# Kernel tuning notes

Hardware: AMD Instinct MI355X
Metric: run time of the kernel (lower is better)

Reference implementation:

```python
import math
import jax, jax.numpy as jnp
from jax import lax
import numpy as np

D_MODEL = 2048
BATCH = 32
SEQ = 256
DEPTH = 4
DEC_BATCH = 4
DEC_SEQ = 4096
PAST_LEN = 512

GRID_W = 64
POOL_GROUPS = 4
POOL_WIDTH = 1024
POOL_GROUP_DIM = POOL_WIDTH // POOL_GROUPS
POOL_WINDOWS = (2, 4, 8, 16)
DIFF_HEADS = 8
DIFF_QK_DIM = 64
DIFF_V_DIM = 128
DIFF_QK_WIDTH = DIFF_HEADS * 2 * DIFF_QK_DIM
DIFF_WIDTH = DIFF_HEADS * DIFF_V_DIM
NA_HEADS = 8
NA_HEAD_DIM = 128
NA_WIDTH = NA_HEADS * NA_HEAD_DIM
NA_WIN_R = 8
NA_WIN_C = 16
NA_KEY_COLS = 2 * NA_WIN_C
SGU_GROUPS = 4
SGU_WIDTH = 1024
SGU_CHUNK = 128
MIX_WIDTH = POOL_WIDTH + DIFF_WIDTH
EVEN_SPLITS = (POOL_WIDTH, POOL_WIDTH, DIFF_QK_WIDTH, DIFF_QK_WIDTH, DIFF_WIDTH, DIFF_WIDTH)
ODD_SPLITS = (NA_WIDTH, NA_WIDTH, NA_WIDTH, NA_WIDTH, SGU_WIDTH, SGU_WIDTH, SGU_WIDTH)
EVEN_IN = sum(EVEN_SPLITS)
ODD_IN = sum(ODD_SPLITS)
QUERY_BLOCK = 128
ROPE_BASE = 10000.0
ROPE_AXIS_DIM = DIFF_QK_DIM // 2
LN_EPS = 1e-5
NEG_INF = -1e30
DEEPNORM_ALPHA = (2 * DEPTH) ** 0.25
DEEPNORM_BETA = (8 * DEPTH) ** -0.25


def split_cols(x, sizes):
    idx = [int(i) for i in np.cumsum(sizes)[:-1]]
    return jnp.split(x, idx, axis=-1)


def layer_norm(x, g, b=None):
    xf = x.astype(jnp.float32)
    mu = jnp.mean(xf, -1, keepdims=True)
    var = jnp.mean(jnp.square(xf - mu), -1, keepdims=True)
    y = ((xf - mu) * lax.rsqrt(var + LN_EPS)).astype(x.dtype) * g
    return y if b is None else y + b


def rms_norm(x, g):
    xf = x.astype(jnp.float32)
    y = xf * lax.rsqrt(jnp.mean(jnp.square(xf), -1, keepdims=True) + LN_EPS)
    return y.astype(x.dtype) * g


def ada_params(cond, w_mod, b_mod):
    m = jax.nn.silu(cond) @ w_mod + b_mod
    return jnp.split(m, 3, axis=-1)


def _rotate(x, ang):
    cos = jnp.cos(ang).astype(x.dtype)
    sin = jnp.sin(ang).astype(x.dtype)
    x1, x2 = jnp.split(x, 2, axis=-1)
    return jnp.concatenate([x1 * cos - x2 * sin, x1 * sin + x2 * cos], axis=-1)


def rope_2d(x):
    L = x.shape[2]
    t = jnp.arange(L)
    row = (t // GRID_W).astype(jnp.float32)[:, None]
    col = (t % GRID_W).astype(jnp.float32)[:, None]
    inv = 1.0 / (ROPE_BASE ** (jnp.arange(0, ROPE_AXIS_DIM, 2, dtype=jnp.float32) / ROPE_AXIS_DIM))
    xr, xc = jnp.split(x, 2, axis=-1)
    return jnp.concatenate([_rotate(xr, row * inv), _rotate(xc, col * inv)], axis=-1)


def map_query_blocks(fn, *qs):
    b, h, L, _ = qs[0].shape
    nb = L // QUERY_BLOCK
    blocks = tuple(jnp.moveaxis(q.reshape(b, h, nb, QUERY_BLOCK, q.shape[-1]), 2, 0) for q in qs)
    out = lax.map(fn, blocks)
    return jnp.moveaxis(out, 0, 2).reshape(b, h, L, out.shape[-1])


def softmax_attention(q, k, v):
    scale = q.shape[-1] ** -0.5

    def block(qs):
        (qb,) = qs
        s = jnp.einsum('bhqd,bhkd->bhqk', qb, k).astype(jnp.float32) * scale
        p = jax.nn.softmax(s, axis=-1).astype(v.dtype)
        return jnp.einsum('bhqk,bhkd->bhqd', p, v)

    return map_query_blocks(block, q)


def diff_attention(q1, q2, k1, k2, v, lam):
    scale = DIFF_QK_DIM ** -0.5

    def block(qs):
        qb1, qb2 = qs
        s1 = jnp.einsum('bhqd,bhkd->bhqk', qb1, k1).astype(jnp.float32) * scale
        s2 = jnp.einsum('bhqd,bhkd->bhqk', qb2, k2).astype(jnp.float32) * scale
        p = jax.nn.softmax(s1, axis=-1) - lam * jax.nn.softmax(s2, axis=-1)
        return jnp.einsum('bhqk,bhkd->bhqd', p.astype(v.dtype), v)

    return map_query_blocks(block, q1, q2)


def _na_column_tables():
    ncb = GRID_W // NA_WIN_C
    blk = np.arange(ncb)
    qcol = blk[:, None] * NA_WIN_C + np.arange(NA_WIN_C)[None, :]
    kstart = np.clip(blk * NA_WIN_C - NA_WIN_C // 2, 0, GRID_W - NA_KEY_COLS)
    kcol = kstart[:, None] + np.arange(NA_KEY_COLS)[None, :]
    cstart = np.clip(qcol - NA_WIN_C // 2, 0, GRID_W - NA_WIN_C)
    valid = (kcol[:, None, :] >= cstart[:, :, None]) & (kcol[:, None, :] < cstart[:, :, None] + NA_WIN_C)
    dc = np.clip(kcol[:, None, :] - qcol[:, :, None] + NA_WIN_C - 1, 0, 2 * NA_WIN_C - 2)
    return kcol, valid, dc


def neighborhood_attention(q, k, v, ck, cv, rpb):
    B, H, L, d = q.shape
    rows = L // GRID_W
    win_r = min(NA_WIN_R, rows)
    ncb = GRID_W // NA_WIN_C
    kcol, valid, dc = _na_column_tables()
    nloc = win_r * NA_KEY_COLS
    kg = k.reshape(B, H, rows, GRID_W, d)
    vg = v.reshape(B, H, rows, GRID_W, v.shape[-1])
    qg = jnp.moveaxis(q.reshape(B, H, rows, ncb, NA_WIN_C, d), 2, 0)
    mask = jnp.asarray(np.broadcast_to(valid[:, :, None, :], (ncb, NA_WIN_C, win_r, NA_KEY_COLS)).reshape(ncb, NA_WIN_C, nloc))
    rpb_cols = rpb[:, :, dc]
    scale = d ** -0.5

    def row_step(args):
        r, qr = args
        rs = jnp.clip(r - win_r // 2, 0, rows - win_r)
        kr = lax.dynamic_slice_in_dim(kg, rs, win_r, axis=2)
        vr = lax.dynamic_slice_in_dim(vg, rs, win_r, axis=2)
        kb = jnp.moveaxis(kr[:, :, :, kcol, :], 2, 3).reshape(B, H, ncb, nloc, d)
        vb = jnp.moveaxis(vr[:, :, :, kcol, :], 2, 3).reshape(B, H, ncb, nloc, vr.shape[-1])
        dr = rs + jnp.arange(win_r) - r + NA_WIN_R - 1
        bias = jnp.transpose(rpb_cols[:, dr], (0, 2, 3, 1, 4)).reshape(H, ncb, NA_WIN_C, nloc)
        s_loc = jnp.einsum('bhnqd,bhnkd->bhnqk', qr, kb).astype(jnp.float32) * scale + bias.astype(jnp.float32)
        s_loc = jnp.where(mask, s_loc, NEG_INF)
        s_ctx = jnp.einsum('bhnqd,bhpd->bhnqp', qr, ck).astype(jnp.float32) * scale
        p = jax.nn.softmax(jnp.concatenate([s_loc, s_ctx], axis=-1), axis=-1).astype(v.dtype)
        return (jnp.einsum('bhnqk,bhnkd->bhnqd', p[..., :nloc], vb)
                + jnp.einsum('bhnqp,bhpd->bhnqd', p[..., nloc:], cv))

    out = lax.map(row_step, (jnp.arange(rows), qg))
    return jnp.moveaxis(out, 0, 2).reshape(B, H, L, out.shape[-1])


def multi_scale_pool(x, w_pool, pool_scale):
    B, L, C = x.shape
    xf = x.reshape(B, L, POOL_GROUPS, POOL_GROUP_DIM).astype(jnp.float32)
    cs = jnp.concatenate([jnp.zeros_like(xf[:, :1]), jnp.cumsum(xf, axis=1)], axis=1)
    t = jnp.arange(L)[:, None]
    half = jnp.asarray(POOL_WINDOWS)[None, :] // 2
    lo = jnp.clip(t - half, 0, L)
    hi = jnp.clip(t + half, 0, L)
    g = jnp.arange(POOL_GROUPS)[None, :]
    win_sum = cs[:, hi, g] - cs[:, lo, g]
    cnt = (hi - lo).astype(jnp.float32)[None, :, :, None]
    pooled = (win_sum / cnt - xf).astype(x.dtype)
    mixed = jnp.einsum('blgc,gcd->blgd', pooled, w_pool)
    return mixed.reshape(B, L, C) * pool_scale


def spatial_gating(u, v, ln_g, w_s, b_s):
    B, L, C = v.shape
    n = L // SGU_CHUNK
    vn = layer_norm(v, ln_g).reshape(B, n, SGU_CHUNK, SGU_GROUPS, C // SGU_GROUPS)
    s = jnp.einsum('gij,bnjgc->bnigc', w_s, vn) + jnp.transpose(b_s)[:, :, None]
    return u * s.reshape(B, L, C)


def even_branch(h, w_in, pool_w, pool_scale, diff_lam, diff_subln, layer_idx, ctx_k=None, ctx_v=None):
    B, L, _ = h.shape
    a_in, a_gate, q, k, v, b_gate = split_cols(h @ w_in, EVEN_SPLITS)
    ya = multi_scale_pool(a_in, pool_w, pool_scale) * jax.nn.silu(a_gate)
    q = q.reshape(B, L, DIFF_HEADS, 2, DIFF_QK_DIM).transpose(0, 2, 1, 3, 4)
    k = k.reshape(B, L, DIFF_HEADS, 2, DIFF_QK_DIM).transpose(0, 2, 1, 3, 4)
    v = v.reshape(B, L, DIFF_HEADS, DIFF_V_DIM).transpose(0, 2, 1, 3)
    q1, q2, k1, k2 = q[:, :, :, 0], q[:, :, :, 1], k[:, :, :, 0], k[:, :, :, 1]
    lam_init = 0.8 - 0.6 * math.exp(-0.3 * layer_idx)
    lam = (jnp.exp(jnp.sum(diff_lam[0] * diff_lam[1]).astype(jnp.float32))
           - jnp.exp(jnp.sum(diff_lam[2] * diff_lam[3]).astype(jnp.float32)) + lam_init)
    if ctx_k is None:
        new_k, new_v = jnp.concatenate([k1, k2], axis=-1), v
        kk1, kk2, vv = k1, k2, v
    else:
        new_k = new_v = None
        q1, q2 = rope_2d(q1), rope_2d(q2)
        kk1 = jnp.concatenate([rope_2d(k1), ctx_k[..., :DIFF_QK_DIM]], axis=2)
        kk2 = jnp.concatenate([rope_2d(k2), ctx_k[..., DIFF_QK_DIM:]], axis=2)
        vv = jnp.concatenate([v, ctx_v], axis=2)
    o = diff_attention(q1, q2, kk1, kk2, vv, lam)
    o = rms_norm(o, diff_subln) * (1.0 - lam_init)
    yb = o.transpose(0, 2, 1, 3).reshape(B, L, DIFF_WIDTH) * jax.nn.silu(b_gate)
    return jnp.concatenate([ya, yb], axis=-1), new_k, new_v


def odd_branch(h, w_in, rpb, sgu_ln, sgu_w, sgu_b, ctx_k=None, ctx_v=None):
    B, L, _ = h.shape
    q, k, v, c_gate, u, vs, d_gate = split_cols(h @ w_in, ODD_SPLITS)
    q, k, v = (t.reshape(B, L, NA_HEADS, NA_HEAD_DIM).transpose(0, 2, 1, 3) for t in (q, k, v))
    if ctx_k is None:
        new_k, new_v = k, v
        o = softmax_attention(q, k, v)
    else:
        new_k = new_v = None
        o = neighborhood_attention(q, k, v, ctx_k, ctx_v, rpb)
    yc = o.transpose(0, 2, 1, 3).reshape(B, L, NA_WIDTH) * jax.nn.silu(c_gate)
    yd = spatial_gating(u, vs, sgu_ln, sgu_w, sgu_b) * jax.nn.silu(d_gate)
    return jnp.concatenate([yc, yd], axis=-1), new_k, new_v


def setup_inputs(seed: int = 0) -> dict:
    key = jax.random.key(seed)
    ks = iter(jax.random.split(key, 64))

    def nrm(shape, s):
        return jax.random.normal(next(ks), shape, jnp.float32) * s

    d = {}
    d["x_prompt"] = nrm((BATCH, SEQ, D_MODEL), 1.0)
    d["x_sample"] = nrm((DEC_BATCH, DEC_SEQ, D_MODEL), 1.0)
    for l in range(DEPTH):
        if l % 2 == 0:
# ... rest of the reference not shown
```

## Files before the change

kernel.hip:

```cpp
#include <hip/hip_runtime.h>
#include <hip/hip_cooperative_groups.h>
#include <cstdio>
namespace cg = cooperative_groups;

#define DI __device__ __forceinline__
typedef unsigned short u16;
typedef unsigned int u32;
using bf16x8 = __attribute__((ext_vector_type(8))) short;
using f32x4 = __attribute__((ext_vector_type(4))) float;
using f32x16 = __attribute__((ext_vector_type(16))) float;
using u32x4 = __attribute__((ext_vector_type(4))) unsigned;
using u32x2 = __attribute__((ext_vector_type(2))) unsigned;
typedef __bf16 bf2_t __attribute__((ext_vector_type(2)));
typedef float f2_t __attribute__((ext_vector_type(2)));

#ifndef MULTI
#define MULTI 0
#endif
#ifndef REP0
#define REP0 1
#endif
#ifndef REP1
#define REP1 1
#endif
#ifndef ZERO_MASK
#define ZERO_MASK 0
#endif

constexpr int T_ALL = 24576, TP = 8192, DM = 2048;
constexpr float LOG2E = 1.4426950408889634f;
constexpr float ALPHA = 1.6817928305074290f;
constexpr float LN_EPS = 1e-5f;
constexpr int LDS_BYTES = 76288;
constexpr int NPHASE = 18;

constexpr size_t SZ_WIN_E = (size_t)6144 * 2048 * 2, SZ_WIN_O = (size_t)7168 * 2048 * 2;
constexpr size_t WS_WINT = 0;
constexpr size_t WS_WOUTT = WS_WINT + 2 * SZ_WIN_E + 2 * SZ_WIN_O;
constexpr size_t WS_POOLWT = WS_WOUTT + (size_t)4 * 2048 * 2048 * 2;
constexpr size_t WS_SGUW = WS_POOLWT + (size_t)2 * 4 * 256 * 256 * 2;
constexpr size_t WS_CK = WS_SGUW + (size_t)2 * 4 * 128 * 128 * 2;
constexpr size_t WS_CVT = WS_CK + (size_t)4 * 4194304;
constexpr size_t WS_MOD = WS_CVT + (size_t)4 * 4194304;
constexpr size_t WS_ROPE = WS_MOD + (size_t)4 * 5 * 6144 * 4;
constexpr size_t WS_H = WS_ROPE + 8192;
constexpr size_t WS_PROJ = WS_H + (size_t)T_ALL * 2048 * 2;
constexpr size_t WS_VT = WS_PROJ + (size_t)T_ALL * 7168 * 2;
constexpr size_t WS_END = WS_VT + (size_t)T_ALL * 1024 * 2;

struct Params {
  const float* in[52];
  float* out;
  unsigned char* ws;
  int ph_lo, ph_hi;
};

DI size_t ws_wint(int l) { return WS_WINT + (size_t)(l >> 1) * (SZ_WIN_E + SZ_WIN_O) + ((l & 1) ? SZ_WIN_E : 0); }

DI u32 pk2(float a, float b) { f2_t v = {a, b}; bf2_t r = __builtin_convertvector(v, bf2_t); return __builtin_bit_cast(u32, r); }
DI float bflo(u32 w) { return __uint_as_float(w << 16); }
DI float bfhi(u32 w) { return __uint_as_float(w & 0xffff0000u); }
DI float bf1(u16 w) { return __uint_as_float(((u32)w) << 16); }
DI float ex2(float x) { return __builtin_amdgcn_exp2f(x); }
DI float silu(float x) { return x / (1.f + __expf(-x)); }
DI f32x4 mfma16(bf16x8 a, bf16x8 b, f32x4 c) { return __builtin_amdgcn_mfma_f32_16x16x32_bf16(a, b, c, 0, 0, 0); }
DI f32x16 mfma32(bf16x8 a, bf16x8 b, f32x16 c) { return __builtin_amdgcn_mfma_f32_32x32x16_bf16(a, b, c, 0, 0, 0); }
DI bf16x8 ld8(const u16* p) { return *reinterpret_cast<const bf16x8*>(p); }
DI int opq(int x) { asm volatile("" : "+v"(x)); return x; }
#define TIDX opq((int)threadIdx.x)

DI void tr_tile(const float* __restrict__ src, size_t ld_src, u16* __restrict__ dst, size_t ld_dst, float* sT) {
  const int tid = TIDX;
  const int r = tid >> 4, c4 = (tid & 15) * 4;
#pragma unroll
  for (int i = 0; i < 4; ++i) {
    float4 v = *reinterpret_cast<const float4*>(src + (size_t)(r + 16 * i) * ld_src + c4);
    float* d = sT + (r + 16 * i) * 65 + c4;
    d[0] = v.x; d[1] = v.y; d[2] = v.z; d[3] = v.w;
  }
  __syncthreads();
  const int n = tid >> 2, ks = (tid & 3) * 16;
  u32 w[8];
#pragma unroll
  for (int j = 0; j < 8; ++j) w[j] = pk2(sT[(ks + 2 * j) * 65 + n], sT[(ks + 2 * j + 1) * 65 + n]);
  u32x4* o = reinterpret_cast<u32x4*>(dst + (size_t)n * ld_dst + ks);
  o[0] = u32x4{w[0], w[1], w[2], w[3]};
  o[1] = u32x4{w[4], w[5], w[6], w[7]};
  __syncthreads();
}

DI void cvt8(const float* __restrict__ src, u16* __restrict__ dst) {
  float4 a = *reinterpret_cast<const float4*>(src);
  float4 b = *reinterpret_cast<const float4*>(src + 4);
  *reinterpret_cast<u32x4*>(dst) = u32x4{pk2(a.x, a.y), pk2(a.z, a.w), pk2(b.x, b.y), pk2(b.z, b.w)};
}

DI void mod_item(const Params& p, int i, unsigned char* lds) {
  const int tid = TIDX;
  const int l = i / 96, n0 = (i % 96) * 64;
  float* sS = reinterpret_cast<float*>(lds);
  float* red = sS + 5 * 2048;
  const float* c = p.in[10];
  const float* cctx = p.in[11];
  for (int e = tid; e < 5 * 2048; e += 256) {
    int v = e >> 11, k = e & 2047;
    float x = (v == 0) ? cctx[k] : c[(v - 1) * 2048 + k];
    sS[e] = silu(x);
  }
  __syncthreads();
  const int kk = tid >> 4, c4 = (tid & 15) * 4;
  const float* W = p.in[12 + 10 * l] + n0 + c4;
  f32x4 acc[5];
#pragma unroll
  for (int v = 0; v < 5; ++v) acc[v] = f32x4{0.f, 0.f, 0.f, 0.f};
#pragma unroll 8
  for (int k = kk; k < 2048; k += 16) {
    float4 w = *reinterpret_cast<const float4*>(W + (size_t)k * 6144);
#pragma unroll
    for (int v = 0; v < 5; ++v) {
      float s = sS[v * 2048 + k];
      acc[v][0] += s * w.x; acc[v][1] += s * w.y; acc[v][2] += s * w.z; acc[v][3] += s * w.w;
    }
  }
#pragma unroll
  for (int v = 0; v < 5; ++v)
#pragma unroll
    for (int q = 0; q < 4; ++q) red[(kk * 5 + v) * 64 + c4 + q] = acc[v][q];
  __syncthreads();
  for (int t2 = tid; t2 < 320; t2 += 256) {
    int v = t2 >> 6, n = t2 & 63;
    float s = 0.f;
#pragma unroll
    for (int k2 = 0; k2 < 16; ++k2) s += red[(k2 * 5 + v) * 64 + n];
    float* mod = reinterpret_cast<float*>(p.ws + WS_MOD);
    mod[(size_t)(l * 5 + v) * 6144 + n0 + n] = s + p.in[13 + 10 * l][n0 + n];
  }
  __syncthreads();
}

DI void phase_prep(const Params& p, unsigned char* lds) {
  constexpr int N_MOD = 384, N_TRWIN = 13312, N_TRWOUT = 4096, N_TRPOOL = 128, N_SGU = 64, N_CK = 4096, N_CV = 2048;
  constexpr int TOTAL = N_MOD + N_TRWIN + N_TRWOUT + N_TRPOOL + N_SGU + N_CK + N_CV + 1;
  const int tid = TIDX;
  float* sT = reinterpret_cast<float*>(lds);
  for (int it = blockIdx.x; it < TOTAL; it += gridDim.x) {
    int i = it;
    if (i < N_MOD) { mod_item(p, i, lds); continue; }
    i -= N_MOD;
    if (i < N_TRWIN) {
      int l, base;
      if (i < 3072) { l = 0; base = 0; } else if (i < 6656) { l = 1; base = 3072; } else if (i < 9728) { l = 2; base = 6656; } else { l = 3; base = 9728; }
      i -= base;
      const int N = (l & 1) ? 7168 : 6144, nN = N / 64;
      const int kt = i / nN, nt = i % nN;
      tr_tile(p.in[14 + 10 * l] + (size_t)kt * 64 * N + nt * 64, N,
              reinterpret_cast<u16*>(p.ws + ws_wint(l)) + (size_t)nt * 64 * 2048 + kt * 64, 2048, sT);
      continue;
    }
    i -= N_TRWIN;
    if (i < N_TRWOUT) {
      const int l = i >> 10, r = i & 1023, kt = r >> 5, nt = r & 31;
      tr_tile(p.in[15 + 10 * l] + (size_t)kt * 64 * 2048 + nt * 64, 2048,
              reinterpret_cast<u16*>(p.ws + WS_WOUTT) + (size_t)l * 2048 * 2048 + (size_t)nt * 64 * 2048 + kt * 64, 2048, sT);
      continue;
    }
    i -= N_TRWOUT;
    if (i < N_TRPOOL) {
      const int e = i >> 6, r = i & 63, g = r >> 4, t = r & 15, kt = t >> 2, nt = t & 3;
      tr_tile(p.in[18 + 20 * e] + (size_t)g * 65536 + kt * 64 * 256 + nt * 64, 256,
              reinterpret_cast<u16*>(p.ws + WS_POOLWT) + (size_t)e * 262144 + g * 65536 + nt * 64 * 256 + kt * 64, 256, sT);
      continue;
    }
    i -= N_TRPOOL;
    if (i < N_SGU) {
      const int e = i >> 5, ch = i & 31;
      const size_t off = (size_t)ch * 2048 + tid * 8;
      cvt8(p.in[30 + 20 * e] + off, reinterpret_cast<u16*>(p.ws + WS_SGUW) + (size_t)e * 65536 + off);
      continue;
    }
    i -= N_SGU;
    if (i < N_CK) {
      const int l = i >> 10, ch = i & 1023;
      const size_t off = (size_t)ch * 2048 + tid * 8;
      cvt8(p.in[2 + 2 * l] + off, reinterpret_cast<u16*>(p.ws + WS_CK) + (size_t)l * 2097152 + off);
      continue;
    }
    i -= N_CK;
    if (i < N_CV) {
      const int l = i >> 9, r = i & 511, bh = r >> 4, t = r & 15, kt = t >> 1, nt = t & 1;
      tr_tile(p.in[3 + 2 * l] + (size_t)bh * 65536 + kt * 64 * 128 + nt * 64, 128,
              reinterpret_cast<u16*>(p.ws + WS_CVT) + (size_t)l * 2097152 + (size_t)bh * 65536 + nt * 64 * 512 + kt * 64, 512, sT);
      continue;
    }
    {
      float* rc = reinterpret_cast<float*>(p.ws + WS_ROPE);
      for (int e = tid; e < 1024; e += 256) {
        int pos = e >> 4, fi = e & 15;
        float inv = 1.0f / powf(10000.0f, (float)(2 * fi) / 32.0f);
        float ang = (float)pos * inv;
        rc[e] = cosf(ang);
        rc[1024 + e] = sinf(ang);
      }
    }
  }
}

DI void phase_mod0(const Params& p) {
  const int tid = TIDX;
  const float* mod = reinterpret_cast<const float*>(p.ws + WS_MOD);
  u16* H = reinterpret_cast<u16*>(p.ws + WS_H);
  for (int it = blockIdx.x; it < T_ALL / 4; it += gridDim.x) {
#pragma unroll
    for (int rr = 0; rr < 4; ++rr) {
      const int row = it * 4 + rr;
      const int cond = row < TP ? 0 : 1 + ((row - TP) >> 12);
      const float* src = row < TP ? p.in[0] + (size_t)row * 2048 : p.in[1] + (size_t)(row - TP) * 2048;
      const int e = tid * 8;
      const float* sh = mod + (size_t)cond * 6144 + e;
      float4 a = *reinterpret_cast<const float4*>(src + e), b = *reinterpret_cast<const float4*>(src + e + 4);
      float4 s0 = *reinterpret_cast<const float4*>(sh), s1 = *reinterpret_cast<const float4*>(sh + 4);
      float4 c0 = *reinterpret_cast<const float4*>(sh + 2048), c1 = *reinterpret_cast<const float4*>(sh + 2052);
      u32x4 o = {pk2(a.x * (1.f + c0.x) + s0.x, a.y * (1.f + c0.y) + s0.y), pk2(a.z * (1.f + c0.z) + s0.z, a.w * (1.f + c0.w) + s0.w),
                 pk2(b.x * (1.f + c1.x) + s1.x, b.y * (1.f + c1.y) + s1.y), pk2(b.z * (1.f + c1.z) + s1.z, b.w * (1.f + c1.w) + s1.w)};
      *reinterpret_cast<u32x4*>(H + (size_t)row * 2048 + e) = o;
    }
  }
}

enum { G_IN_EVEN = 0, G_IN_ODD = 1, G_OUT = 2 };

template <bool TR>
DI void gemm_tile(const u16* ga, const u16* gb, u16* sA, u16* sB, int tid, int wr, int wc, int fr, int fo0, int fo1, f32x4 (&acc)[4][4]) {
  constexpr int K = 2048;
#pragma unroll
  for (int a = 0; a < 4; ++a)
#pragma unroll
    for (int b = 0; b < 4; ++b) acc[a][b] = f32x4{0.f, 0.f, 0.f, 0.f};
#define GSTAGE(B_, KT_)                                                                                                   \
  _Pragma("unroll") for (int i = 0; i < 4; ++i) {                                                                         \
    __builtin_amdgcn_global_load_lds((const unsigned*)(ga + (size_t)i * 32 * K + (KT_) * 64),                             \
                                     (unsigned*)(sA + (B_) * 8192 + i * 2048 + tid * 8), 16, 0, 0);                       \
    __builtin_amdgcn_global_load_lds((const unsigned*)(gb + (size_t)i * 32 * K + (KT_) * 64),                             \
                                     (unsigned*)(sB + (B_) * 8192 + i * 2048 + tid * 8), 16, 0, 0);                       \
  }
  GSTAGE(0, 0)
  asm volatile("s_waitcnt vmcnt(0)" ::: "memory");
  __syncthreads();
  for (int kt = 0; kt < K / 64; ++kt) {
    const int buf = kt & 1;
    if (kt + 1 < K / 64) { GSTAGE(buf ^ 1, kt + 1) }
    const u16* cA = sA + buf * 8192 + (wr * 64 + fr) * 64;
    const u16* cB = sB + buf * 8192 + (wc * 64 + fr) * 64;
#pragma unroll
    for (int ks = 0; ks < 2; ++ks) {
      const int fo = ks ? fo1 : fo0;
      bf16x8 af[4], bfr[4];
#pragma unroll
      for (int m = 0; m < 4; ++m) af[m] = ld8(cA + m * 1024 + fo);
#pragma unroll
      for (int n = 0; n < 4; ++n) bfr[n] = ld8(cB + n * 1024 + fo);
#pragma unroll
      for (int m = 0; m < 4; ++m)
#pragma unroll
        for (int n = 0; n < 4; ++n) acc[m][n] = TR ? mfma16(bfr[n], af[m], acc[m][n]) : mfma16(af[m], bfr[n], acc[m][n]);
    }
    asm volatile("s_waitcnt vmcnt(0)" ::: "memory");
    __syncthreads();
  }
#undef GSTAGE
}

template <int MODE>
DI void gemm_phase(const Params& p, int l, unsigned char* lds) {
  constexpr int K = 2048;
  constexpr int N = (MODE == G_OUT) ? 2048 : (MODE == G_IN_EVEN ? 6144 : 7168);
  constexpr int NC = (MODE == G_IN_EVEN) ? 6144 : 7168;
  constexpr int nTn = N / 128;
  constexpr int TOTAL = nTn * 192;
  const u16* A = reinterpret_cast<const u16*>(p.ws + WS_H);
  const u16* Bt = (MODE == G_OUT) ? reinterpret_cast<const u16*>(p.ws + WS_WOUTT) + (size_t)l * 2048 * 2048
                                  : reinterpret_cast<const u16*>(p.ws + ws_wint(l));
  u16* sA = reinterpret_cast<u16*>(lds);
  u16* sB = sA + 2 * 128 * 64;
  const int tid = TIDX, lane = tid & 63, wid = tid >> 6;
  const int wr = wid >> 1, wc = wid & 1, fr = lane & 15, fq = lane >> 4;
  const int lrow = tid >> 3;
  const int csrc = ((tid & 7) ^ ((lrow >> 1) & 7)) * 8;
  const int swz = (fr >> 1) & 7;
  const int fo0 = (fq ^ swz) * 8, fo1 = ((4 + fq) ^ swz) * 8;
  u16* PROJ = reinterpret_cast<u16*>(p.ws + WS_PROJ);
  u16* VT = reinterpret_cast<u16*>(p.ws + WS_VT);
  const float* mod = reinterpret_cast<const float*>(p.ws + WS_MOD);
  const float* ropeC = reinterpret_cast<const float*>(p.ws + WS_ROPE);
  const float* ropeS = ropeC + 1024;

  for (int it = blockIdx.x; it < TOTAL; it += gridDim.x) {
    constexpr int PN = nTn / 8;
    const int rnd = it >> 9, vb = it & 511, q = rnd * 8 + (vb & 7), jj = vb >> 3;
    const int tm = (q / PN) * 8 + (jj & 7), tn = (q % PN) * 8 + (jj >> 3);
    const u16* ga = A + (size_t)(tm * 128 + lrow) * K + csrc;
    const u16* gb = Bt + (size_t)(tn * 128 + lrow) * K + csrc;
    f32x4 acc[4][4];
    const bool prompt = tm < 64;
    const int R0 = tm * 128 + wr * 64, C0 = tn * 128 + wc * 64;
    if (MODE == G_OUT) {
      gemm_tile<true>(ga, gb, sA, sB, tid, wr, wc, fr, fo0, fo1, acc);
      const int cond = prompt ? 0 : 1 + ((tm * 128 - TP) >> 12);
      const float* gate = mod + (size_t)(l * 5 + cond) * 6144 + 4096;
      float* X = p.out;
#pragma unroll
      for (int n = 0; n < 4; ++n) {
        const int col = C0 + n * 16 + 4 * fq;
        const float4 g4 = *reinterpret_cast<const float4*>(gate + col);
#pragma unroll
        for (int m = 0; m < 4; ++m) {
          const int row = R0 + m * 16 + fr;
          float4 xo;
          if (l == 0) xo = prompt ? *reinterpret_cast<const float4*>(p.in[0] + (size_t)row * 2048 + col)
                                  : *reinterpret_cast<const float4*>(p.in[1] + (size_t)(row - TP) * 2048 + col);
          else xo = *reinterpret_cast<const float4*>(X + (size_t)row * 2048 + col);
          float4 o;
          o.x = ALPHA * xo.x + g4.x * acc[m][n][0]; o.y = ALPHA * xo.y + g4.y * acc[m][n][1];
          o.z = ALPHA * xo.z + g4.z * acc[m][n][2]; o.w = ALPHA * xo.w + g4.w * acc[m][n][3];
          *reinterpret_cast<float4*>(X + (size_t)row * 2048 + col) = o;
        }
      }
    } else {
      const int sec = tn >> 3;
      const int SEC_Q = (MODE == G_IN_EVEN) ? 2 : 0, SEC_K = (MODE == G_IN_EVEN) ? 3 : 1, SEC_V = (MODE == G_IN_EVEN) ? 4 : 2;
      if (sec == SEC_V) {
        gemm_tile<false>(ga, gb, sA, sB, tid, wr, wc, fr, fo0, fo1, acc);
        const int rowb = R0 + fq * 4;
        const int hh = tn & 7;
        float* vout = p.out + (size_t)T_ALL * 2048 + (size_t)(2 * l + 1) * 8388608;
#pragma unroll
        for (int m = 0; m < 4; ++m) {
          const int row = rowb + m * 16;
#pragma unroll
          for (int n = 0; n < 4; ++n) {
            const int dv = wc * 64 + n * 16 + fr;
            u32x2 w = {pk2(acc[m][n][0], acc[m][n][1]), pk2(acc[m][n][2], acc[m][n][3])};
            if (prompt) {
              const int b = row >> 8, t = row & 255;
              *reinterpret_cast<u32x2*>(VT + ((size_t)((b * 8 + hh) * 128 + dv)) * 256 + t) = w;
#pragma unroll
              for (int j = 0; j < 4; ++j) vout[((size_t)((b * 8 + hh) * 256 + t + j)) * 128 + dv] = acc[m][n][j];
            } else {
              const int rs = row - TP, b = rs >> 12, t = rs & 4095;
              *reinterpret_cast<u32x2*>(VT + 8388608 + ((size_t)((b * 8 + hh) * 128 + dv)) * 4096 + t) = w;
            }
          }
        }
      } else {
        gemm_tile<true>(ga, gb, sA, sB, tid, wr, wc, fr, fo0, fo1, acc);
        const bool isq = sec == SEC_Q, isk = sec == SEC_K;
        const bool rope = (MODE == G_IN_EVEN) && (isq || isk) && !prompt;
        const float qs = (MODE == G_IN_EVEN) ? 0.125f * LOG2E : 0.08838834764831845f * LOG2E;
        if (isk && prompt) {
          const int hh = tn & 7;
          float* kout = p.out + (size_t)T_ALL * 2048 + (size_t)(2 * l) * 8388608;
#pragma unroll
          for (int m = 0; m < 4; ++m) {
            const int row = R0 + m * 16 + fr, b = row >> 8, t = row & 255;
#pragma unroll
            for (int n = 0; n < 4; ++n) {
              const int d = wc * 64 + n * 16 + 4 * fq;
              *reinterpret_cast<float4*>(kout + ((size_t)((b * 8 + hh) * 256 + t)) * 128 + d) =
                  float4{acc[m][n][0], acc[m][n][1], acc[m][n][2], acc[m][n][3]};
            }
          }
        }
        if (rope) {
#pragma unroll
          for (int m = 0; m < 4; ++m) {
            const int t = (R0 + m * 16 + fr - TP) & 4095;
#pragma unroll
            for (int ax = 0; ax < 2; ++ax) {
              const int pos = ax ? (t & 63) : (t >> 6);
              const float4 cs = *reinterpret_cast<const float4*>(ropeC + pos * 16 + 4 * fq);
              const float4 sn = *reinterpret_cast<const float4*>(ropeS + pos * 16 + 4 * fq);
              const float c4[4] = {cs.x, cs.y, cs.z, cs.w}, s4[4] = {sn.x, sn.y, sn.z, sn.w};
#pragma unroll
              for (int j = 0; j < 4; ++j) {
                const float x1 = acc[m][2 * ax][j], x2 = acc[m][2 * ax + 1][j];
                acc[m][2 * ax][j] = x1 * c4[j] - x2 * s4[j];
                acc[m][2 * ax + 1][j] = x1 * s4[j] + x2 * c4[j];
              }
            }
          }
        }
        const float sc = isq ? qs : 1.0f;
#pragma unroll
        for (int m = 0; m < 4; ++m) {
          const int row = R0 + m * 16 + fr;
#pragma unroll
          for (int n = 0; n < 4; ++n) {
            const int col = C0 + n * 16 + 4 * fq;
            *reinterpret_cast<u32x2*>(PROJ + (size_t)row * NC + col) =
                u32x2{pk2(acc[m][n][0] * sc, acc[m][n][1] * sc), pk2(acc[m][n][2] * sc, acc[m][n][3] * sc)};
          }
        }
      }
    }
  }
}

DI void phase_ln(const Params& p, int l) {
  const int tid_ = TIDX, lane = tid_ & 63, wid = tid_ >> 6;
  const float* g = p.in[16 + 10 * l];
  const float* bb = p.in[17 + 10 * l];
  const float* mod = reinterpret_cast<const float*>(p.ws + WS_MOD);
  u16* H = reinterpret_cast<u16*>(p.ws + WS_H);
  float* X = p.out;
  for (int it = blockIdx.x; it < T_ALL / 4; it += gridDim.x) {
    const int row = it * 4 + wid;
    float* xr = X + (size_t)row * 2048;
    float4 v[8];
    float s = 0.f;
#pragma unroll
    for (int i = 0; i < 8; ++i) {
      v[i] = *reinterpret_cast<const float4*>(xr + (i * 64 + lane) * 4);
      s += v[i].x + v[i].y + v[i].z + v[i].w;
    }
#pragma unroll
    for (int o = 32; o >= 1; o >>= 1) s += __shfl_xor(s, o);
    const float mu = s * (1.f / 2048.f);
    float ss = 0.f;
#pragma unroll
    for (int i = 0; i < 8; ++i) {
      float a = v[i].x - mu, b = v[i].y - mu, c = v[i].z - mu, d = v[i].w - mu;
      ss += a * a + b * b + c * c + d * d;
    }
#pragma unroll
    for (int o = 32; o >= 1; o >>= 1) ss += __shfl_xor(ss, o);
    const float rstd = rsqrtf(ss * (1.f / 2048.f) + LN_EPS);
    const int cond = row < TP ? 0 : 1 + ((row - TP) >> 12);
    const float* sh = mod + (size_t)((l + 1) * 5 + cond) * 6144;
#pragma unroll
    for (int i = 0; i < 8; ++i) {
      const int e = (i * 64 + lane) * 4;
      float4 gg = *reinterpret_cast<const float4*>(g + e), b4 = *reinterpret_cast<const float4*>(bb + e);
      float4 y;
      y.x = (v[i].x - mu) * rstd * gg.x + b4.x; y.y = (v[i].y - mu) * rstd * gg.y + b4.y;
      y.z = (v[i].z - mu) * rstd * gg.z + b4.z; y.w = (v[i].w - mu) * rstd * gg.w + b4.w;
      *reinterpret_cast<float4*>(xr + e) = y;
      if (l < 3) {
        float4 s0 = *reinterpret_cast<const float4*>(sh + e), c0 = *reinterpret_cast<const float4*>(sh + 2048 + e);
        u32x2 o = {pk2(y.x * (1.f + c0.x) + s0.x, y.y * (1.f + c0.y) + s0.y), pk2(y.z * (1.f + c0.z) + s0.z, y.w * (1.f + c0.w) + s0.w)};
        *reinterpret_cast<u32x2*>(H + (size_t)row * 2048 + e) = o;
      }
    }
  }
}

struct AttnSrc {
  const u16* k0; const u16* vt0; int ks0, vs0, n0;
  const u16* k1; const u16* vt1; int ks1, vs1, n1;
};

template <int DQK>
DI void attn_ldg(const AttnSrc& s, int j, u32x4 (&rk)[DQK / 32], u32x4 (&rv)[4]) {
  const u16* kb; const u16* vb; int ks, vs;
  if (j < s.n0) { kb = s.k0 + (size_t)j * 64 * s.ks0; vb = s.vt0 + j * 64; ks = s.ks0; vs = s.vs0; }
  else { const int jj = j - s.n0; kb = s.k1 + (size_t)jj * 64 * s.ks1; vb = s.vt1 + jj * 64; ks = s.ks1; vs = s.vs1; }
  constexpr int CPR = DQK / 8;
  const int tid = TIDX;
#pragma unroll
  for (int i = 0; i < DQK / 32; ++i) {
    const int c = tid + 256 * i, row = c / CPR, kc = c % CPR;
    rk[i] = *reinterpret_cast<const u32x4*>(kb + (size_t)row * ks + kc * 8);
  }
#pragma unroll
  for (int i = 0; i < 4; ++i) {
    const int c = tid + 256 * i, row = c >> 3, kc = c & 7;
    rv[i] = *reinterpret_cast<const u32x4*>(vb + (size_t)row * vs + kc * 8);
  }
}
template <int DQK>
DI void attn_sts(u16* sK, u16* sVT, const u32x4 (&rk)[DQK / 32], const u32x4 (&rv)[4]) {
  constexpr int CPR = DQK / 8;
  const int tid = TIDX;
#pragma unroll
  for (int i = 0; i < DQK / 32; ++i) {
    const int c = tid + 256 * i, row = c / CPR, kc = c % CPR;
    *reinterpret_cast<u32x4*>(sK + row * (DQK + 8) + kc * 8) = rk[i];
  }
#pragma unroll
  for (int i = 0; i < 4; ++i) {
    const int c = tid + 256 * i, row = c >> 3, kc = c & 7;
    *reinterpret_cast<u32x4*>(sVT + row * 72 + kc * 8) = rv[i];
  }
}

template <int DQK, bool NA>
DI void attn_run(const AttnSrc& src, const u16* qblk, int qstride, u16* sQ, u16* sK, u16* sVT, f32x16 (&O)[4], float& l_out,
                 int qr, int qc, int rsmin, const float* sBias) {
  const int tid = TIDX, lane = tid & 63, wid = tid >> 6;
  const int r = lane & 31, h = lane >> 5;
  const int pr = (r & 0x13) | ((r & 4) << 1) | ((r & 8) >> 1);
  constexpr int CPR = DQK / 8, QS = DQK + 8;
  __syncthreads();
#pragma unroll
  for (int i = 0; i < DQK / 16; ++i) {
    const int c = tid + 256 * i, row = c / CPR, kc = c % CPR;
    *reinterpret_cast<u32x4*>(sQ + row * QS + kc * 8) = *reinterpret_cast<const u32x4*>(qblk + (size_t)row * qstride + kc * 8);
  }
#pragma unroll
  for (int d = 0; d < 4; ++d)
#pragma unroll
    for (int i = 0; i < 16; ++i) O[d][i] = 0.f;
  float m = -1e30f, l = 0.f;
  const int nt = src.n0 + src.n1;
  const int rsq = min(max(qr - 4, 0), 56);
  const int cs = min(max(qc - 8, 0), 48);
  const u16* qw = sQ + (wid * 32 + r) * QS + 8 * h;
  const u16* kw = sK + pr * QS + 8 * h;
  const u16* vw = sVT + r * 72 + 8 * h;
  u32x4 rk[DQK / 32], rv[4];
  attn_ldg<DQK>(src, 0, rk, rv);
#pragma unroll 1
  for (int j = 0; j < nt; ++j) {
    if (j > 0) __syncthreads();
    attn_sts<DQK>(sK, sVT, rk, rv);
    __syncthreads();
    if (j + 1 < nt) attn_ldg<DQK>(src, j + 1, rk, rv);
    __builtin_amdgcn_sched_barrier(0);
    bool active = true;
    int kr = 0;
    if (NA && j >= src.n0) { kr = rsmin + (j - src.n0); active = (kr >= rsq) && (kr < rsq + 8); }
    if (active) {
      f32x16 s[2];
      __builtin_amdgcn_s_setprio(1);
#pragma unroll
      for (int t = 0; t < 2; ++t) {
#pragma unroll
        for (int i = 0; i < 16; ++i) s[t][i] = 0.f;
#pragma unroll
        for (int ks = 0; ks < DQK / 16; ++ks) {
          bf16x8 a = ld8(kw + t * 32 * QS + ks * 16);
          bf16x8 q = ld8(qw + ks * 16);
          s[t] = mfma32(a, q, s[t]);
        }
      }
      __builtin_amdgcn_s_setprio(0);
      if (NA && j >= src.n0) {
        const float* bp = sBias + (kr - qr + 7) * 31 + (8 * h - qc + 15);
        const int kb = 8 * h - cs;
#pragma unroll
        for (int t = 0; t < 2; ++t)
#pragma unroll
          for (int i = 0; i < 16; ++i) {
            const int ko = t * 32 + 16 * (i >> 3) + (i & 7);
            const bool ok = (unsigned)(ko + kb) < 16u;
            const float bv = bp[ko];
            s[t][i] = ok ? s[t][i] + bv : -1e30f;
          }
      }
      float mx = -1e30f;
#pragma unroll
      for (int t = 0; t < 2; ++t)
#pragma unroll
        for (int i = 0; i < 16; ++i) mx = fmaxf(mx, s[t][i]);
      mx = fmaxf(mx, __shfl_xor(mx, 32));
      if (__builtin_amdgcn_ballot_w64(mx > m + 8.0f) != 0ull) {
        const float mn = fmaxf(m, mx);
        const float alpha = ex2(m - mn);
        l *= alpha;
        m = mn;
#pragma unroll
        for (int d = 0; d < 4; ++d)
#pragma unroll
          for (int i = 0; i < 16; ++i) O[d][i] *= alpha;
      }
      float rsum = 0.f;
#pragma unroll
      for (int t = 0; t < 2; ++t)
#pragma unroll
        for (int i = 0; i < 16; ++i) { const float e = ex2(s[t][i] - m); s[t][i] = e; rsum += e; }
      rsum += __shfl_xor(rsum, 32);
      l += rsum;
      __builtin_amdgcn_s_setprio(1);
#pragma unroll
      for (int s4 = 0; s4 < 4; ++s4) {
        const int t = s4 >> 1, b0 = (s4 & 1) * 8;
        u32x4 w = {pk2(s[t][b0], s[t][b0 + 1]), pk2(s[t][b0 + 2], s[t][b0 + 3]), pk2(s[t][b0 + 4], s[t][b0 + 5]), pk2(s[t][b0 + 6], s[t][b0 + 7])};
        const bf16x8 pf = __builtin_bit_cast(bf16x8, w);
#pragma unroll
        for (int d = 0; d < 4; ++d) {
          bf16x8 a = ld8(vw + d * 32 * 72 + s4 * 16);
          O[d] = mfma32(a, pf, O[d]);
        }
      }
      __builtin_amdgcn_s_setprio(0);
    }
  }
  l_out = l;
}

DI void heavy_map(int it, int& bh, int& qb) { const int x = it & 7, idx = it >> 3; bh = x + 8 * (idx >> 5); qb = idx & 31; }

DI void diff_item(const Params& p, int l, bool sample, int bh, int qb, unsigned char* lds) {
  constexpr int NC = 6144;
  const int tid_ = TIDX, lane = tid_ & 63, wid = tid_ >> 6, r = lane & 31, h = lane >> 5;
  const int b = bh >> 3, hd = bh & 7;
  u16* sQ = reinterpret_cast<u16*>(lds);
  u16* sK = sQ + 128 * 136;
  u16* sVT = sK + 64 * 136;
  const u16* PROJ = reinterpret_cast<const u16*>(p.ws + WS_PROJ);
  const u16* VT = reinterpret_cast<const u16*>(p.ws + WS_VT);
  const int seq0 = sample ? TP + b * 4096 : b * 256;
  const int token = seq0 + qb * 128 + wid * 32 + r;
  const float* dl = p.in[20 + 10 * l];
  float pa = dl[lane] * dl[64 + lane], pb = dl[128 + lane] * dl[192 + lane];
#pragma unroll
  for (int o = 32; o >= 1; o >>= 1) { pa += __shfl_xor(pa, o); pb += __shfl_xor(pb, o); }
  const float lam_init = 0.8f - 0.6f * __expf(-0.3f * (float)l);
  const float lam = __expf(pa) - __expf(pb) + lam_init;

  u32 o1p[32];
  f32x16 O[4];
  float lsum;
#pragma unroll
  for (int comp = 0; comp < 2; ++comp) {
    AttnSrc s;
    if (sample) {
      s.k0 = reinterpret_cast<const u16*>(p.ws + WS_CK) + (size_t)l * 2097152 + (size_t)bh * 65536 + comp * 64; s.ks0 = 128;
      s.vt0 = reinterpret_cast<const u16*>(p.ws + WS_CVT) + (size_t)l * 2097152 + (size_t)bh * 65536; s.vs0 = 512; s.n0 = 8;
      s.k1 = PROJ + (size_t)seq0 * NC + 3072 + hd * 128 + comp * 64; s.ks1 = NC;
      s.vt1 = VT + 8388608 + (size_t)bh * 128 * 4096; s.vs1 = 4096; s.n1 = 64;
    } else {
      s.k0 = nullptr; s.vt0 = nullptr; s.ks0 = 0; s.vs0 = 0; s.n0 = 0;
      s.k1 = PROJ + (size_t)seq0 * NC + 3072 + hd * 128 + comp * 64; s.ks1 = NC;
      s.vt1 = VT + (size_t)bh * 128 * 256; s.vs1 = 256; s.n1 = 4;
    }
    const u16* qblk = PROJ + (size_t)(seq0 + qb * 128) * NC + 2048 + hd * 128 + comp * 64;
    attn_run<64, false>(s, qblk, NC, sQ, sK, sVT, O, lsum, 0, 0, 0, nullptr);
    const float inv = 1.f / lsum;
    if (comp == 0) {
#pragma unroll
      for (int d = 0; d < 4; ++d)
#pragma unroll
        for (int i = 0; i < 8; ++i) o1p[d * 8 + i] = pk2(O[d][2 * i] * inv, O[d][2 * i + 1] * inv);
    } else {
      float ssq = 0.f;
#pragma unroll
      for (int d = 0; d < 4; ++d)
#pragma unroll
        for (int i = 0; i < 8; ++i) {
          const u32 w = o1p[d * 8 + i];
          const float a = bflo(w) - lam * O[d][2 * i] * inv, c = bfhi(w) - lam * O[d][2 * i + 1] * inv;
          O[d][2 * i] = a; O[d][2 * i + 1] = c;
          ssq += a * a + c * c;
        }
      ssq += __shfl_xor(ssq, 32);
      const float rn = rsqrtf(ssq * (1.f / 128.f) + LN_EPS) * (1.f - lam_init);
      const float* subln = p.in[21 + 10 * l];
      const u16* gp = PROJ + (size_t)token * NC + 5120 + hd * 128;
      u16* yp = reinterpret_cast<u16*>(p.ws + WS_H) + (size_t)token * 2048 + 1024 + hd * 128;
#pragma unroll
      for (int d = 0; d < 4; ++d)
#pragma unroll
        for (int q = 0; q < 4; ++q) {
          const int dv = d * 32 + 8 * q + 4 * h;
          const u32x2 gw = *reinterpret_cast<const u32x2*>(gp + dv);
          const float4 sl = *reinterpret_cast<const float4*>(subln + dv);
          const float y0 = O[d][4 * q] * rn * sl.x * silu(bflo(gw[0]));
          const float y1 = O[d][4 * q + 1] * rn * sl.y * silu(bfhi(gw[0]));
          const float y2 = O[d][4 * q + 2] * rn * sl.z * silu(bflo(gw[1]));
          const float y3 = O[d][4 * q + 3] * rn * sl.w * silu(bfhi(gw[1]));
          *reinterpret_cast<u32x2*>(yp + dv) = (ZERO_MASK & 2) ? u32x2{0u, 0u} : u32x2{pk2(y0, y1), pk2(y2, y3)};
        }
    }
  }
}

DI void pool_item(const Params& p, int l, int pi, unsigned char* lds) {
  constexpr int NC = 6144;
  const int tid = TIDX, lane = tid & 63, wid = tid >> 6, fr = lane & 15, fq = lane >> 4;
  const int tb = pi >> 2, g = pi & 3, row0 = tb * 64;
  const int L = row0 < TP ? 256 : 4096;
  const int t0 = row0 < TP ? (row0 & 255) : ((row0 - TP) & 4095);
  u16* sIn = reinterpret_cast<u16*>(lds);
  u16* sP = sIn + 80 * 264;
  const u16* PROJ = reinterpret_cast<const u16*>(p.ws + WS_PROJ);
  __syncthreads();
#pragma unroll
  for (int i = 0; i < 10; ++i) {
    const int c = tid + 256 * i, rr = c >> 5, oc = c & 31;
    const int t = t0 - 8 + rr;
    u32x4 v = {0u, 0u, 0u, 0u};
    if (t >= 0 && t < L) v = *reinterpret_cast<const u32x4*>(PROJ + (size_t)(row0 - 8 + rr) * NC + g * 256 + oc * 8);
    *reinterpret_cast<u32x4*>(sIn + rr * 264 + oc * 8) = v;
  }
  __syncthreads();
  {
    const int oc = tid & 31, seg = tid >> 5;
    const int half = 1 << g;
#pragma unroll 1
    for (int tt = 0; tt < 8; ++tt) {
      const int tl = seg * 8 + tt, t = t0 + tl;
      const int lo = max(t - half, 0), hi = min(t + half, L);
      float a[8];
#pragma unroll
      for (int k = 0; k < 8; ++k) a[k] = 0.f;
      for (int s = lo; s < hi; ++s) {
        const u32x4 v = *reinterpret_cast<const u32x4*>(sIn + (s - t0 + 8) * 264 + oc * 8);
#pragma unroll
        for (int k = 0; k < 4; ++k) { a[2 * k] += bflo(v[k]); a[2 * k + 1] += bfhi(v[k]); }
      }
      const float ic = 1.f / (float)(hi - lo);
      const u32x4 x = *reinterpret_cast<const u32x4*>(sIn + (tl + 8) * 264 + oc * 8);
      u32x4 o;
#pragma unroll
      for (int k = 0; k < 4; ++k) o[k] = pk2(a[2 * k] * ic - bflo(x[k]), a[2 * k + 1] * ic - bfhi(x[k]));
      *reinterpret_cast<u32x4*>(sP + tl * 264 + oc * 8) = o;
    }
  }
  __syncthreads();
  const u16* W = reinterpret_cast<const u16*>(p.ws + WS_POOLWT) + (size_t)(l >> 1) * 262144 + (size_t)g * 65536;
  f32x4 acc[4][4];
#pragma unroll
  for (int a = 0; a < 4; ++a)
#pragma unroll
    for (int b = 0; b < 4; ++b) acc[a][b] = f32x4{0.f, 0.f, 0.f, 0.f};
#pragma unroll 2
  for (int ks = 0; ks < 8; ++ks) {
    bf16x8 af[4], bfr[4];
#pragma unroll
    for (int m = 0; m < 4; ++m) af[m] = ld8(sP + (m * 16 + fr) * 264 + ks * 32 + fq * 8);
#pragma unroll
    for (int n = 0; n < 4; ++n) bfr[n] = ld8(W + (size_t)(wid * 64 + n * 16 + fr) * 256 + ks * 32 + fq * 8);
#pragma unroll
    for (int m = 0; m < 4; ++m)
#pragma unroll
      for (int n = 0; n < 4; ++n) acc[m][n] = mfma16(bfr[n], af[m], acc[m][n]);
  }
  const float* pscale = p.in[19 + 10 * l];
  u16* Y = reinterpret_cast<u16*>(p.ws + WS_H);
#pragma unroll
  for (int n = 0; n < 4; ++n) {
    const int col = g * 256 + wid * 64 + n * 16 + 4 * fq;
    const float4 sc = *reinterpret_cast<const float4*>(pscale + col);
#pragma unroll
    for (int m = 0; m < 4; ++m) {
      const int row = row0 + m * 16 + fr;
      const u32x2 gw = *reinterpret_cast<const u32x2*>(PROJ + (size_t)row * NC + 1024 + col);
      float y0 = acc[m][n][0] * sc.x * silu(bflo(gw[0])), y1 = acc[m][n][1] * sc.y * silu(bfhi(gw[0]));
      float y2 = acc[m][n][2] * sc.z * silu(bflo(gw[1])), y3 = acc[m][n][3] * sc.w * silu(bfhi(gw[1]));
      if (ZERO_MASK & 1) { y0 = y1 = y2 = y3 = 0.f; }
      *reinterpret_cast<u32x2*>(Y + (size_t)row * 2048 + col) = u32x2{pk2(y0, y1), pk2(y2, y3)};
    }
  }
}

DI void phase_mix_even(const Params& p, int l, unsigned char* lds) {
#pragma unroll 1
  for (int it = blockIdx.x; it < 1024; it += gridDim.x) { int bh, qb; heavy_map(it, bh, qb); diff_item(p, l, true, bh, qb, lds); }
#pragma unroll 1
  for (int it = blockIdx.x; it < 512; it += gridDim.x) diff_item(p, l, false, it >> 1, it & 1, lds);
#pragma unroll 1
  for (int it = blockIdx.x; it < 1536; it += gridDim.x) pool_item(p, l, it, lds);
}

DI void na_item(const Params& p, int l, bool sample, int bh, int qb, unsigned char* lds) {
  constexpr int NC = 7168;
  const int tid = TIDX, lane = tid & 63, wid = tid >> 6, r = lane & 31, h = lane >> 5;
  const int b = bh >> 3, hd = bh & 7;
  u16* sQ = reinterpret_cast<u16*>(lds);
  u16* sK = sQ + 128 * 136;
  u16* sVT = sK + 64 * 136;
  float* sBias = reinterpret_cast<float*>(sVT + 128 * 72) + 64;
  const u16* PROJ = reinterpret_cast<const u16*>(p.ws + WS_PROJ);
  const u16* VT = reinterpret_cast<const u16*>(p.ws + WS_VT);
  const int seq0 = sample ? TP + b * 4096 : b * 256;
  const int token = seq0 + qb * 128 + wid * 32 + r;
  AttnSrc s;
  int qr = 0, qc = 0, rsmin = 0;
  f32x16 O[4];
  float lsum;
  const u16* qblk = PROJ + (size_t)(seq0 + qb * 128) * NC + hd * 128;
  if (sample) {
    __syncthreads();
    const float* rpb = p.in[18 + 10 * l] + hd * 465;
    for (int e = tid; e < 465; e += 256) sBias[e] = rpb[e] * LOG2E;
    const int r0 = qb * 2;
    qr = r0 + (wid >> 1); qc = (wid & 1) * 32 + r;
    rsmin = min(max(r0 - 4, 0), 56);
    const int rs1 = min(max(r0 - 3, 0), 56);
    s.k0 = reinterpret_cast<const u16*>(p.ws + WS_CK) + (size_t)l * 2097152 + (size_t)bh * 65536; s.ks0 = 128;
    s.vt0 = reinterpret_cast<const u16*>(p.ws + WS_CVT) + (size_t)l * 2097152 + (size_t)bh * 65536; s.vs0 = 512; s.n0 = 8;
    s.k1 = PROJ + (size_t)(seq0 + rsmin * 64) * NC + 1024 + hd * 128; s.ks1 = NC;
    s.vt1 = VT + 8388608 + (size_t)bh * 128 * 4096 + rsmin * 64; s.vs1 = 4096; s.n1 = rs1 + 8 - rsmin;
    attn_run<128, true>(s, qblk, NC, sQ, sK, sVT, O, lsum, qr, qc, rsmin, sBias);
  } else {
    s.k0 = nullptr; s.vt0 = nullptr; s.ks0 = 0; s.vs0 = 0; s.n0 = 0;
    s.k1 = PROJ + (size_t)seq0 * NC + 1024 + hd * 128; s.ks1 = NC;
    s.vt1 = VT + (size_t)bh * 128 * 256; s.vs1 = 256; s.n1 = 4;
    attn_run<128, false>(s, qblk, NC, sQ, sK, sVT, O, lsum, 0, 0, 0, nullptr);
  }
  const float inv = 1.f / lsum;
  const u16* gp = PROJ + (size_t)token * NC + 3072 + hd * 128;
  u16* yp = reinterpret_cast<u16*>(p.ws + WS_H) + (size_t)token * 2048 + hd * 128;
#pragma unroll
  for (int d = 0; d < 4; ++d)
#pragma unroll
    for (int q = 0; q < 4; ++q) {
      const int dv = d * 32 + 8 * q + 4 * h;
      const u32x2 gw = *reinterpret_cast<const u32x2*>(gp + dv);
      const float y0 = O[d][4 * q] * inv * silu(bflo(gw[0]));
      const float y1 = O[d][4 * q + 1] * inv * silu(bfhi(gw[0]));
      const float y2 = O[d][4 * q + 2] * inv * silu(bflo(gw[1]));
      const float y3 = O[d][4 * q + 3] * inv * silu(bfhi(gw[1]));
      *reinterpret_cast<u32x2*>(yp + dv) = (ZERO_MASK & 4) ? u32x2{0u, 0u} : u32x2{pk2(y0, y1), pk2(y2, y3)};
    }
}

DI void sgu_item(const Params& p, int l, int si, unsigned char* lds) {
  constexpr int NC = 7168;
  const int tid = TIDX, lane = tid & 63, wid = tid >> 6, fr = lane & 15, fq = lane >> 4;
  const int ch = si >> 2, g = si & 3, row0 = ch * 128;
  u16* vnT = reinterpret_cast<u16*>(lds);
  float* sMu = reinterpret_cast<float*>(vnT + 256 * 136);
  float* sRs = sMu + 128;
  const u16* PROJ = reinterpret_cast<const u16*>(p.ws + WS_PROJ);
  __syncthreads();
  {
    const int grp = tid >> 4, ln = tid & 15;
#pragma unroll 1
    for (int rr = 0; rr < 8; ++rr) {
      const u16* src = PROJ + (size_t)(row0 + grp * 8 + rr) * NC + 5120;
      float s = 0.f, ss = 0.f;
#pragma unroll
      for (int c8 = 0; c8 < 8; ++c8) {
        const u32x4 v = *reinterpret_cast<const u32x4*>(src + (ln + 16 * c8) * 8);
#pragma unroll
        for (int k = 0; k < 4; ++k) { const float a = bflo(v[k]), b = bfhi(v[k]); s += a + b; ss += a * a + b * b; }
      }
#pragma unroll
      for (int o = 8; o >= 1; o >>= 1) { s += __shfl_xor(s, o); ss += __shfl_xor(ss, o); }
      const float mu = s * (1.f / 1024.f);
      const float var = fmaxf(ss * (1.f / 1024.f) - mu * mu, 0.f);
      if (ln == 0) { sMu[grp * 8 + rr] = mu; sRs[grp * 8 + rr] = rsqrtf(var + LN_EPS); }
    }
  }
  __syncthreads();
  {
    const int j = tid & 127, hf = tid >> 7;
    const float mu = sMu[j], rs = sRs[j];
    const float* lng = p.in[19 + 10 * l] + g * 256;
    const u16* src = PROJ + (size_t)(row0 + j) * NC + 5120 + g * 256;
#pragma unroll 1
    for (int oc = hf * 16; oc < hf * 16 + 16; ++oc) {
      const u32x4 v = *reinterpret_cast<const u32x4*>(src + oc * 8);
      const float4 g0 = *reinterpret_cast<const float4*>(lng + oc * 8), g1 = *reinterpret_cast<const float4*>(lng + oc * 8 + 4);
      const float gg[8] = {g0.x, g0.y, g0.z, g0.w, g1.x, g1.y, g1.z, g1.w};
#pragma unroll
      for (int k = 0; k < 4; ++k) {
        const float a = (bflo(v[k]) - mu) * rs * gg[2 * k], b = (bfhi(v[k]) - mu) * rs * gg[2 * k + 1];
        const u32 w = pk2(a, b);
        vnT[(oc * 8 + 2 * k) * 136 + j] = (u16)(w & 0xffffu);
        vnT[(oc * 8 + 2 * k + 1) * 136 + j] = (u16)(w >> 16);
      }
    }
  }
  __syncthreads();
  const u16* W = reinterpret_cast<const u16*>(p.ws + WS_SGUW) + (size_t)(l >> 1) * 65536 + (size_t)g * 16384;
  const float* bs = p.in[21 + 10 * l] + g * 128;
  u16* Y = reinterpret_cast<u16*>(p.ws + WS_H);
#pragma unroll 1
  for (int ih = 0; ih < 2; ++ih) {
    f32x4 acc[4][4];
#pragma unroll
    for (int a = 0; a < 4; ++a)
#pragma unroll
      for (int b = 0; b < 4; ++b) acc[a][b] = f32x4{0.f, 0.f, 0.f, 0.f};
#pragma unroll
    for (int ks = 0; ks < 4; ++ks) {
      bf16x8 af[4], bfr[4];
#pragma unroll
      for (int m = 0; m < 4; ++m) af[m] = ld8(W + (size_t)(ih * 64 + m * 16 + fr) * 128 + ks * 32 + fq * 8);
#pragma unroll
      for (int n = 0; n < 4; ++n) bfr[n] = ld8(vnT + (wid * 64 + n * 16 + fr) * 136 + ks * 32 + fq * 8);
#pragma unroll
      for (int m = 0; m < 4; ++m)
#pragma unroll
        for (int n = 0; n < 4; ++n) acc[m][n] = mfma16(bfr[n], af[m], acc[m][n]);
    }
#pragma unroll
    for (int m = 0; m < 4; ++m) {
      const int ii = ih * 64 + m * 16 + fr;
      const float bias = bs[ii];
      const size_t rb = (size_t)(row0 + ii) * NC;
#pragma unroll
      for (int n = 0; n < 4; ++n) {
        const int c = g * 256 + wid * 64 + n * 16 + 4 * fq;
        const u32x2 uw = *reinterpret_cast<const u32x2*>(PROJ + rb + 4096 + c);
        const u32x2 dw = *reinterpret_cast<const u32x2*>(PROJ + rb + 6144 + c);
        float y0 = bflo(uw[0]) * (acc[m][n][0] + bias) * silu(bflo(dw[0])), y1 = bfhi(uw[0]) * (acc[m][n][1] + bias) * silu(bfhi(dw[0]));
        float y2 = bflo(uw[1]) * (acc[m][n][2] + bias) * silu(bflo(dw[1])), y3 = bfhi(uw[1]) * (acc[m][n][3] + bias) * silu(bfhi(dw[1]));
        if (ZERO_MASK & 8) { y0 = y1 = y2 = y3 = 0.f; }
        *reinterpret_cast<u32x2*>(Y + (size_t)(row0 + ii) * 2048 + 1024 + c) = u32x2{pk2(y0, y1), pk2(y2, y3)};
      }
    }
  }
}

DI void phase_mix_odd(const Params& p, int l, unsigned char* lds) {
#pragma unroll 1
  for (int it = blockIdx.x; it < 1024; it += gridDim.x) { int bh, qb; heavy_map(it, bh, qb); na_item(p, l, true, bh, qb, lds); }
#pragma unroll 1
  for (int it = blockIdx.x; it < 512; it += gridDim.x) na_item(p, l, false, it >> 1, it & 1, lds);
#pragma unroll 1
  for (int it = blockIdx.x; it < 768; it += gridDim.x) sgu_item(p, l, it, lds);
}

__global__ void __launch_bounds__(256, 2) fwd_megakernel(Params p) {
  extern __shared__ __attribute__((aligned(16))) unsigned char lds[];
  cg::grid_group grid = cg::this_grid();
  for (int ph = p.ph_lo; ph < p.ph_hi; ++ph) {
    if (ph == 0) phase_prep(p, lds);
    else if (ph == 1) phase_mod0(p);
    else {
      const int l = (ph - 2) >> 2, s = (ph - 2) & 3;
      if (s == 0) { for (int rep = 0; rep < REP0; ++rep) { if (l & 1) gemm_phase<G_IN_ODD>(p, l, lds); else gemm_phase<G_IN_EVEN>(p, l, lds); } }
      else if (s == 1) { for (int rep = 0; rep < REP1; ++rep) { if (l & 1) phase_mix_odd(p, l, lds); else phase_mix_even(p, l, lds); } }
      else if (s == 2) gemm_phase<G_OUT>(p, l, lds);
      else phase_ln(p, l);
    }
    if (ph + 1 < p.ph_hi) {
      grid.sync();
    }
  }
}

extern "C" void kernel_launch(void* const* d_in, const int* in_sizes, int n_in, void* d_out, int out_size, void* d_ws, size_t ws_size,
                              hipStream_t stream) {
  static int grid_blocks = 0;
  if (grid_blocks == 0) {
    if (n_in != 52 || ws_size < WS_END) {
      fprintf(stderr, "kernel_launch: expected 52 inputs and >= %zu bytes of workspace; got %d, %zu\n", (size_t)WS_END, n_in, ws_size);
      grid_blocks = -1;
      return;
    }
    int dev = 0, cus = 0, per_cu = 0;
    hipGetDevice(&dev);
    hipDeviceGetAttribute(&cus, hipDeviceAttributeMultiprocessorCount, dev);
    hipFuncSetAttribute((const void*)fwd_megakernel, hipFuncAttributeMaxDynamicSharedMemorySize, LDS_BYTES);
    hipOccupancyMaxActiveBlocksPerMultiprocessor(&per_cu, (const void*)fwd_megakernel, 256, LDS_BYTES);
    if (per_cu < 1) per_cu = 1;
    if (per_cu > 2) per_cu = 2;
    grid_blocks = cus * per_cu;
  }
  if (grid_blocks < 0) return;
  Params p{};
  for (int i = 0; i < 52; ++i) p.in[i] = (const float*)d_in[i];
  p.out = (float*)d_out;
  p.ws = (unsigned char*)d_ws;
#if MULTI
  for (int ph = 0; ph < NPHASE; ++ph) {
    p.ph_lo = ph; p.ph_hi = ph + 1;
    hipLaunchKernelGGL(fwd_megakernel, dim3(grid_blocks), dim3(256), LDS_BYTES, stream, p);
  }
#else
  p.ph_lo = 0; p.ph_hi = NPHASE;
  void* args[] = {&p};
  hipError_t e = hipLaunchCooperativeKernel((const void*)fwd_megakernel, dim3(grid_blocks), dim3(256), args, LDS_BYTES, stream);
  if (e != hipSuccess) fprintf(stderr, "cooperative launch failed: %s (grid %d)\n", hipGetErrorString(e), grid_blocks);
#endif
}
```

Baseline: 8.323 ms.

## Double-buffer K/V tiles and keep Q in registers for 64-dim attention

For the DQK=64 attention path, Q fragments are loaded straight into registers instead of being staged in LDS. The freed Q region of LDS becomes a second K/V buffer, so the next tile is stored while the current one is computed, with one barrier per iteration instead of two. This aims to cut barrier stalls and LDS traffic in the differential attention loop. In exchange it raises register pressure and depends on the reused Q region being large enough for the second buffer.

```diff
diff --git a/kernel.hip b/kernel.hip
--- a/kernel.hip
+++ b/kernel.hip
@@ -499,11 +499,18 @@
   const int r = lane & 31, h = lane >> 5;
   const int pr = (r & 0x13) | ((r & 4) << 1) | ((r & 8) >> 1);
   constexpr int CPR = DQK / 8, QS = DQK + 8;
-  __syncthreads();
-#pragma unroll
-  for (int i = 0; i < DQK / 16; ++i) {
-    const int c = tid + 256 * i, row = c / CPR, kc = c % CPR;
-    *reinterpret_cast<u32x4*>(sQ + row * QS + kc * 8) = *reinterpret_cast<const u32x4*>(qblk + (size_t)row * qstride + kc * 8);
+  constexpr bool DB = (DQK == 64);
+  __syncthreads();
+  bf16x8 qf[DB ? DQK / 16 : 1];
+  if constexpr (DB) {
+#pragma unroll
+    for (int ks = 0; ks < DQK / 16; ++ks) qf[ks] = ld8(qblk + (size_t)(wid * 32 + r) * qstride + ks * 16 + 8 * h);
+  } else {
+#pragma unroll
+    for (int i = 0; i < DQK / 16; ++i) {
+      const int c = tid + 256 * i, row = c / CPR, kc = c % CPR;
+      *reinterpret_cast<u32x4*>(sQ + row * QS + kc * 8) = *reinterpret_cast<const u32x4*>(qblk + (size_t)row * qstride + kc * 8);
+    }
   }
 #pragma unroll
   for (int d = 0; d < 4; ++d)
@@ -514,16 +521,33 @@
   const int rsq = min(max(qr - 4, 0), 56);
   const int cs = min(max(qc - 8, 0), 48);
   const u16* qw = sQ + (wid * 32 + r) * QS + 8 * h;
-  const u16* kw = sK + pr * QS + 8 * h;
-  const u16* vw = sVT + r * 72 + 8 * h;
+  u16* sK1 = sQ;
+  u16* sVT1 = sQ + 64 * QS;
   u32x4 rk[DQK / 32], rv[4];
   attn_ldg<DQK>(src, 0, rk, rv);
+  if constexpr (DB) {
+    attn_sts<DQK>(sK, sVT, rk, rv);
+    if (nt > 1) attn_ldg<DQK>(src, 1, rk, rv);
+    __syncthreads();
+  }
 #pragma unroll 1
   for (int j = 0; j < nt; ++j) {
-    if (j > 0) __syncthreads();
-    attn_sts<DQK>(sK, sVT, rk, rv);
-    __syncthreads();
-    if (j + 1 < nt) attn_ldg<DQK>(src, j + 1, rk, rv);
+    const u16* kw;
+    const u16* vw;
+    if constexpr (DB) {
+      const int cur = j & 1;
+      if (j + 1 < nt) { if (cur) attn_sts<DQK>(sK, sVT, rk, rv); else attn_sts<DQK>(sK1, sVT1, rk, rv); }
+      if (j + 2 < nt) attn_ldg<DQK>(src, j + 2, rk, rv);
+      kw = (cur ? sK1 : sK) + pr * QS + 8 * h;
+      vw = (cur ? sVT1 : sVT) + r * 72 + 8 * h;
+    } else {
+      if (j > 0) __syncthreads();
+      attn_sts<DQK>(sK, sVT, rk, rv);
+      __syncthreads();
+      if (j + 1 < nt) attn_ldg<DQK>(src, j + 1, rk, rv);
+      kw = sK + pr * QS + 8 * h;
+      vw = sVT + r * 72 + 8 * h;
+    }
     __builtin_amdgcn_sched_barrier(0);
     bool active = true;
     int kr = 0;
@@ -538,7 +562,8 @@
 #pragma unroll
         for (int ks = 0; ks < DQK / 16; ++ks) {
           bf16x8 a = ld8(kw + t * 32 * QS + ks * 16);
-          bf16x8 q = ld8(qw + ks * 16);
+          bf16x8 q;
+          if constexpr (DB) q = qf[ks]; else q = ld8(qw + ks * 16);
           s[t] = mfma32(a, q, s[t]);
         }
       }
@@ -593,6 +618,7 @@
       }
       __builtin_amdgcn_s_setprio(0);
     }
+    if constexpr (DB) __syncthreads();
   }
   l_out = l;
 }
```

Measured after the change: 8.280 ms. About the same (-0.5%).
